# Performance work log

Measured on AMD Instinct MI355X. Metric: run time of the kernel, lower is better.

## Reference

```python
import math
import jax
import jax.numpy as jnp
from jax import lax
import numpy as np


D_MODEL = 2048
BATCH = 2
SEQ = 16384
DEPTH = 2

GRID_W = 64
CTX_LEN = 256
D_MIX = D_MODEL
S5_WIDTH = D_MIX // 4
POOL_WIDTH = D_MIX // 4
RWKV_WIDTH = D_MIX // 2
S5_GROUP = 16
S5_GROUPS = S5_WIDTH // S5_GROUP
S5_STATE = 64
POOL_WINDOWS = (2, 4, 8, 16)
POOL_GROUP = POOL_WIDTH // len(POOL_WINDOWS)
RWKV_HEAD = 64
RWKV_HEADS = RWKV_WIDTH // RWKV_HEAD
RWKV_LORA = 64
RWKV_CONV = 3
N_DIR = 2
IN_SIZES = (S5_WIDTH, S5_WIDTH, POOL_WIDTH, POOL_WIDTH, 3 * RWKV_WIDTH, RWKV_WIDTH, N_DIR * RWKV_LORA, N_DIR * RWKV_LORA)
IN_OFFSETS = tuple(int(s) for s in np.cumsum(IN_SIZES)[:-1])
D_IN = sum(IN_SIZES)
DEEPNORM_ALPHA = (2 * DEPTH) ** 0.25
DEEPNORM_BETA = (8 * DEPTH) ** -0.25
RWKV_DECAY_SCALE = 0.606531
S5_MAX_RE = -1e-4
ADALN_EPS = 1e-6
LN_EPS = 1e-5
GN_EPS = 64e-5
L2_EPS = 1e-12
F32 = jnp.float32


def _layernorm(x, eps):
    x = x.astype(F32)
    mu = jnp.mean(x, axis=-1, keepdims=True)
    var = jnp.mean(jnp.square(x - mu), axis=-1, keepdims=True)
    return (x - mu) * lax.rsqrt(var + eps)


def _modulation(cond, w_ada, b_ada):
    m = jax.nn.silu(cond.astype(F32)) @ w_ada + b_ada
    return jnp.split(m, 3, axis=-1)


def _split_in(z):
    return jnp.split(z, IN_OFFSETS, axis=-1)


def _short_conv(z, w):
    n = z.shape[1]
    pad = w.shape[0] // 2
    zp = jnp.pad(z.astype(F32), ((0, 0), (pad, pad), (0, 0)))
    out = zp[:, 0:n] * w[0]
    for i in range(1, w.shape[0]):
        out = out + zp[:, i:i + n] * w[i]
    return out


def _s5_discretize(lam_re, lam_im, log_step):
    lam = lax.complex(jnp.minimum(lam_re.astype(F32), S5_MAX_RE), lam_im.astype(F32))
    step = jnp.exp(log_step.astype(F32))[..., None]
    log_lam_bar = lam * step
    b_scale = (jnp.exp(log_lam_bar) - 1.0) / lam
    return log_lam_bar, b_scale


def _s5_scan(bu, log_lam_bar, x0, reverse):
    n = bu.shape[0]
    first = n - 1 if reverse else 0
    bu = bu.at[first].add(jnp.exp(log_lam_bar) * x0)
    counts = jnp.ones((n, 1, 1, 1), F32)

    def combine(earlier, later):
        n_e, b_e = earlier
        n_l, b_l = later
        return n_e + n_l, jnp.exp(log_lam_bar * n_l) * b_e + b_l

    _, states = lax.associative_scan(combine, (counts, bu), reverse=reverse)
    return states


def _s5_states(u, init_states, log_lam_bar, b_scale, b_re, b_im):
    bsz, n, _ = u.shape
    ug = u.astype(F32).reshape(bsz, n, S5_GROUPS, S5_GROUP)
    bu = lax.complex(jnp.einsum('bngi,gpi->nbgp', ug, b_re.astype(F32)),
                     jnp.einsum('bngi,gpi->nbgp', ug, b_im.astype(F32)))
    return [_s5_scan(b_scale[d] * bu, log_lam_bar[d], init_states[d], reverse=(d == 1)) for d in range(N_DIR)]


def _s5_readout(u, states, c_re, c_im, d_skip, w_glu, b_glu):
    u = u.astype(F32)
    bsz, n, _ = u.shape
    y = d_skip * u
    for d in range(N_DIR):
        y_d = (jnp.einsum('nbgp,gip->bngi', states[d].real, c_re[d])
               - jnp.einsum('nbgp,gip->bngi', states[d].imag, c_im[d]))
        y = y + y_d.reshape(bsz, n, S5_WIDTH)
    y = jax.nn.gelu(y)
    return y * jax.nn.sigmoid(y @ w_glu + b_glu)


def _box_mean(z, w, axis):
    n = z.shape[axis]
    lo_off = w // 2
    idx = jnp.arange(n)
    lo = jnp.clip(idx - lo_off, 0, n - 1)
    hi = jnp.clip(idx - lo_off + w - 1, 0, n - 1)
    cs = jnp.cumsum(z, axis=axis)
    cs = jnp.concatenate([jnp.zeros_like(lax.slice_in_dim(cs, 0, 1, axis=axis)), cs], axis=axis)
    total = jnp.take(cs, hi + 1, axis=axis) - jnp.take(cs, lo, axis=axis)
    shape = [1] * z.ndim
    shape[axis] = n
    cnt = (hi - lo + 1).astype(z.dtype).reshape(shape)
    return total / cnt


def _pool_branch(u, w_pool, pool_scale, on_grid):
    u = u.astype(F32)
    bsz, n, _ = u.shape
    outs = []
    for g, (ug, win) in enumerate(zip(jnp.split(u, len(POOL_WINDOWS), axis=-1), POOL_WINDOWS)):
        if on_grid:
            rows = n // GRID_W
            grid = ug.reshape(bsz, rows, GRID_W, POOL_GROUP)
            m = _box_mean(_box_mean(grid, win, 1), win, 2).reshape(bsz, n, POOL_GROUP)
        else:
            m = _box_mean(ug, win, 1)
        outs.append((m - ug) @ w_pool[g])
    return jnp.concatenate(outs, axis=-1) * pool_scale


def _rwkv_scan(s0, r, w, k, v, kk, kka, reverse, want_out):
    def step(s, inp):
        w_t, k_t, v_t, kk_t, kka_t = inp[:5]
        s_kk = jnp.einsum('bhvk,bhk->bhv', s, kk_t)
        s = (s * w_t[:, :, None, :] - s_kk[..., None] * kka_t[:, :, None, :]
             + v_t[..., None] * k_t[:, :, None, :])
        if want_out:
            return s, jnp.einsum('bhvk,bhk->bhv', s, inp[5])
        return s, None

    xs = (w, k, v, kk, kka) + ((r,) if want_out else ())
    s_fin, o = lax.scan(step, s0, tuple(jnp.moveaxis(t, 1, 0) for t in xs), reverse=reverse)
    return s_fin, (jnp.moveaxis(o, 0, 1) if want_out else None)


def _rwkv_sequence(rkv, w_codes, a_codes, init_states, w0, w2, a0, a2, k_k, k_a, r_k, gn_w, gn_b, want_out):
    bsz, n = rkv.shape[:2]

    def heads(t):
        return t.astype(F32).reshape(bsz, n, RWKV_HEADS, RWKV_HEAD)

    r, k, v = (heads(t) for t in jnp.split(rkv, 3, axis=-1))
    kk = k * k_k.reshape(RWKV_HEADS, RWKV_HEAD)
    kk = kk / jnp.maximum(jnp.sqrt(jnp.sum(jnp.square(kk), axis=-1, keepdims=True)), L2_EPS)
    k_a_h = k_a.reshape(RWKV_HEADS, RWKV_HEAD)
    w_codes = w_codes.astype(F32).reshape(bsz, n, N_DIR, RWKV_LORA)
    a_codes = a_codes.astype(F32).reshape(bsz, n, N_DIR, RWKV_LORA)
    finals = []
    o_sum = 0.0
    k_sum = 0.0
    for d in range(N_DIR):
        w = heads(jnp.exp(-RWKV_DECAY_SCALE * jax.nn.sigmoid(w0[d] + jnp.tanh(w_codes[:, :, d]) @ w2[d])))
        a = heads(jax.nn.sigmoid(a0[d] + a_codes[:, :, d] @ a2[d]))
        k_d = k * (1.0 + (a - 1.0) * k_a_h)
        s_fin, o = _rwkv_scan(init_states[d], r, w, k_d, v, kk, kk * a, reverse=(d == 1), want_out=want_out)
        finals.append(s_fin)
        if want_out:
            o_sum = o_sum + o
            k_sum = k_sum + k_d
    if not want_out:
        return None, finals
    mu = jnp.mean(o_sum, axis=-1, keepdims=True)
    var = jnp.mean(jnp.square(o_sum - mu), axis=-1, keepdims=True)
    on = ((o_sum - mu) * lax.rsqrt(var + GN_EPS)).reshape(bsz, n, RWKV_WIDTH) * gn_w + gn_b
    bonus = jnp.sum(r * k_sum * r_k, axis=-1, keepdims=True) * v
    return on + bonus.reshape(bsz, n, RWKV_WIDTH), finals


def _merge(ys, gates, w_out):
    return jnp.concatenate([y * jax.nn.silu(g.astype(F32)) for y, g in zip(ys, gates)], axis=-1) @ w_out


def _layer(x, xc, c, c_ctx, w_ada, b_ada, w_in, conv_rkv, s5_lam_re, s5_lam_im, s5_log_step,
           s5_b_re, s5_b_im, s5_c_re, s5_c_im, s5_d, w_glu, b_glu, w_pool, pool_scale,
           rwkv_w0, rwkv_w2, rwkv_a0, rwkv_a2, rwkv_k_k, rwkv_k_a, rwkv_r_k, gn_w, gn_b,
           w_out, ln_g, ln_b, ctx_out):
    bsz = x.shape[0]
    shift, scale, gate = _modulation(c, w_ada, b_ada)
    shift_c, scale_c, gate_c = _modulation(c_ctx, w_ada, b_ada)
    h = _layernorm(x, ADALN_EPS) * (1.0 + scale[:, None]) + shift[:, None]
    hc = _layernorm(xc, ADALN_EPS) * (1.0 + scale_c) + shift_c
    s5_u, s5_g, pool_u, pool_g, rkv, rwkv_g, w_codes, a_codes = _split_in(h @ w_in)
    s5_uc, s5_gc, pool_uc, pool_gc, rkv_c, rwkv_gc, w_codes_c, a_codes_c = _split_in(hc @ w_in)

    log_lam_bar, b_scale = _s5_discretize(s5_lam_re, s5_lam_im, s5_log_step)
    zero_s5 = jnp.zeros((bsz, S5_GROUPS, S5_STATE), jnp.complex64)
    st_c = _s5_states(s5_uc, (zero_s5, zero_s5), log_lam_bar, b_scale, s5_b_re, s5_b_im)
    st = _s5_states(s5_u, (st_c[0][-1], st_c[1][0]), log_lam_bar, b_scale, s5_b_re, s5_b_im)
    y_s5 = _s5_readout(s5_u, st, s5_c_re, s5_c_im, s5_d, w_glu, b_glu)

    y_pool = _pool_branch(pool_u, w_pool, pool_scale, on_grid=True)

    rwkv_p = (rwkv_w0, rwkv_w2, rwkv_a0, rwkv_a2, rwkv_k_k, rwkv_k_a, rwkv_r_k, gn_w, gn_b)
    zero_rw = jnp.zeros((bsz, RWKV_HEADS, RWKV_HEAD, RWKV_HEAD), F32)
    y_rwkv_c, fin_c = _rwkv_sequence(_short_conv(rkv_c, conv_rkv), w_codes_c, a_codes_c,
                                     (zero_rw, zero_rw), *rwkv_p, want_out=ctx_out)
    y_rwkv, _ = _rwkv_sequence(_short_conv(rkv, conv_rkv), w_codes, a_codes, fin_c, *rwkv_p, want_out=True)

    out = _merge((y_s5, y_pool, y_rwkv), (s5_g, pool_g, rwkv_g), w_out)
    x_new = _layernorm(DEEPNORM_ALPHA * x + gate[:, None] * out, LN_EPS) * ln_g + ln_b

    xc_new = None
    if ctx_out:
        y_s5_c = _s5_readout(s5_uc, st_c, s5_c_re, s5_c_im, s5_d, w_glu, b_glu)
        y_pool_c = _pool_branch(pool_uc, w_pool, pool_scale, on_grid=False)
        out_c = _merge((y_s5_c, y_pool_c, y_rwkv_c), (s5_gc, pool_gc, rwkv_gc), w_out)
        xc_new = _layernorm(DEEPNORM_ALPHA * xc + gate_c * out_c, LN_EPS) * ln_g + ln_b
    return x_new, xc_new


def setup_inputs(seed: int = 0) -> dict:
    key = jax.random.key(seed)
    ks = iter(jax.random.split(key, 40))
    L = DEPTH

    def nrm(shape, s):
        return jax.random.normal(next(ks), shape, F32) * s

    x = nrm((BATCH, SEQ, D_MODEL), 1.0)
    c = nrm((BATCH, D_MODEL), 1.0)
    ctx = nrm((BATCH, CTX_LEN, D_MODEL), 1.0)
    c_ctx = nrm((D_MODEL,), 1.0)
    w_ada = nrm((L, D_MODEL, 3 * D_MODEL), 0.5 * D_MODEL ** -0.5)
    b_ada = nrm((L, 3 * D_MODEL), 0.02)
# ... rest of the reference not shown
```

## Files before the change

kernel.hip:

```cpp
#include <hip/hip_runtime.h>
#include <hip/hip_cooperative_groups.h>
#include <cstdio>
namespace cg = cooperative_groups;

typedef unsigned short bf16_t;
typedef _Float16 h16;
using bf16x8 = __attribute__((ext_vector_type(8))) _Float16;
using f32x4 = __attribute__((ext_vector_type(4))) float;
using h16x4 = __attribute__((ext_vector_type(4))) _Float16;
using h16x8 = __attribute__((ext_vector_type(8))) _Float16;

#define DEV __device__ __forceinline__

constexpr int D = 2048, NLAT = 32768, MTOT = 33280, ZR = 3072, ZC = 3328;
constexpr int NTHREADS = 512;
constexpr int LDS_BYTES = 147456;
constexpr float ALPHA = 1.41421356237f;
constexpr float DECAY_SCALE = 0.606531f;

constexpr size_t al256(size_t x) { return (x + 255) & ~size_t(255); }
constexpr size_t ARR = (size_t)MTOT * 1024;
constexpr size_t OFF_MODS = 0;
constexpr size_t OFF_S5F = al256(OFF_MODS + 2 * 3 * 6144 * 4);
constexpr size_t OFF_PREC = al256(OFF_S5F + (size_t)2 * 32 * 65 * 2 * 64 * 8);
constexpr size_t OFF_WT = al256(OFF_PREC + (size_t)512 * 2048 * 4);
constexpr size_t WT_IN = 0, WT_OUT = 26214400, WT_W2 = 34603008, WT_A2 = 34865152, WT_POOL = 35127296, WT_GLU = 35258368, WT_SIZE = 35782656;
constexpr size_t OFF_ZREST = al256(OFF_WT + 2 * WT_SIZE);
constexpr size_t OFF_REG2 = al256(OFF_ZREST + (size_t)MTOT * ZR * 2);
constexpr size_t OFF_S5Y = OFF_REG2 + 2 * ARR * 2;
constexpr size_t OFF_SCAN = al256(OFF_REG2 + (size_t)MTOT * ZC * 2);
constexpr size_t OFF_H = OFF_SCAN;
constexpr size_t OFF_YM = OFF_SCAN + 6 * ARR * 2;
constexpr size_t WS_END = OFF_SCAN + 8 * ARR * 2;

#ifndef PH_SEQ
#define PH_SEQ 0xDCBA9876543210ull
#define PH_NSTEPS 14
#endif
struct Params {
  const float *x, *c, *ctx, *c_ctx, *w_ada, *b_ada, *w_in, *conv_rkv, *s5_lam_re, *s5_lam_im, *s5_log_step,
      *s5_b_re, *s5_b_im, *s5_c_re, *s5_c_im, *s5_d, *w_glu, *b_glu, *w_pool, *pool_scale,
      *rwkv_w0, *rwkv_w2, *rwkv_a0, *rwkv_a2, *rwkv_k_k, *rwkv_k_a, *rwkv_r_k, *gn_w, *gn_b,
      *w_out, *ln_g, *ln_b;
  float* out;
  char* ws;
};
struct Ctx { int tid, bid, nblk; };

DEV float rcp_f(float x) { return __builtin_amdgcn_rcpf(x); }
DEV float sigmoid_f(float x) { return rcp_f(1.f + __expf(-x)); }
DEV float silu_f(float x) { return x * rcp_f(1.f + __expf(-x)); }
DEV float tanh_f(float x) { float e = __expf(2.f * x); return 1.f - 2.f * rcp_f(e + 1.f); }
DEV float gelu_f(float y) { return 0.5f * y * (1.f + tanh_f(0.7978845608f * (y + 0.044715f * y * y * y))); }
using h16x2 = __attribute__((ext_vector_type(2))) _Float16;
DEV unsigned pack_bf2(float a, float b) { h16x2 v = {(h16)a, (h16)b}; return __builtin_bit_cast(unsigned, v); }
template <int CTRL> DEV float dpp_mov(float v) {
  return __int_as_float(__builtin_amdgcn_update_dpp(0, __float_as_int(v), CTRL, 0xf, 0xf, true));
}
DEV float allreduce16(float v) {
  v += dpp_mov<0xB1>(v);
  v += dpp_mov<0x4E>(v);
  v += dpp_mov<0x141>(v);
  v += dpp_mov<0x140>(v);
  return v;
}
DEV float wave_sum(float v) {
  v = allreduce16(v);
  return __builtin_amdgcn_readlane(__float_as_int(v), 0) == 0 && false ? 0.f :
         __int_as_float(__builtin_amdgcn_readlane(__float_as_int(v), 0)) + __int_as_float(__builtin_amdgcn_readlane(__float_as_int(v), 16)) +
         __int_as_float(__builtin_amdgcn_readlane(__float_as_int(v), 32)) + __int_as_float(__builtin_amdgcn_readlane(__float_as_int(v), 48));
}
DEV float allreduce8(float v) {
  v += dpp_mov<0xB1>(v);
  v += dpp_mov<0x4E>(v);
  v += dpp_mov<0x141>(v);
  return v;
}
DEV void lds_fence() { asm volatile("s_waitcnt lgkmcnt(0)" ::: "memory"); }

DEV void p0_mods_item(const Params& p, const Ctx& cx, int item, char* smem) {
  float* red = (float*)smem;
  float* mods = (float*)(p.ws + OFF_MODS);
  int l = item / 96, chunk = item % 96;
  int tid = cx.tid, kq = tid >> 6, col = tid & 63;
  int n = chunk * 64 + col;
  const float* W = p.w_ada + (size_t)l * 2048 * 6144;
  float a0 = 0, a1 = 0, a2 = 0;
#pragma unroll 8
  for (int k = kq; k < 2048; k += 8) {
    float w = W[(size_t)k * 6144 + n];
    a0 += silu_f(p.c[k]) * w;
    a1 += silu_f(p.c[2048 + k]) * w;
    a2 += silu_f(p.c_ctx[k]) * w;
  }
  red[(kq * 3 + 0) * 64 + col] = a0;
  red[(kq * 3 + 1) * 64 + col] = a1;
  red[(kq * 3 + 2) * 64 + col] = a2;
  __syncthreads();
  if (tid < 192) {
    int r = tid >> 6, cc = tid & 63;
    float s = 0;
#pragma unroll
    for (int q = 0; q < 8; ++q) s += red[(q * 3 + r) * 64 + cc];
    mods[(size_t)(l * 3 + r) * 6144 + chunk * 64 + cc] = s + p.b_ada[(size_t)l * 6144 + chunk * 64 + cc];
  }
}

DEV void p0_transpose_tile(const Params& p, const Ctx& cx, const float* __restrict__ src, bf16_t* __restrict__ dst, int K, int N, int tk, int tn, char* smem) {
  float* T = (float*)smem;
  int tid = cx.tid;
  int k0 = tk * 64, n0 = tn * 64;
  int kk = tid >> 4, n4 = tid & 15;
#pragma unroll
  for (int i = 0; i < 2; ++i) {
    int k = kk + 32 * i;
    float4 v = *(const float4*)(src + (size_t)(k0 + k) * N + n0 + n4 * 4);
    T[k * 65 + n4 * 4 + 0] = v.x; T[k * 65 + n4 * 4 + 1] = v.y; T[k * 65 + n4 * 4 + 2] = v.z; T[k * 65 + n4 * 4 + 3] = v.w;
  }
  __syncthreads();
  int n = tid >> 3, k8 = tid & 7;
  uint4 o;
  o.x = pack_bf2(T[(k8 * 8 + 0) * 65 + n], T[(k8 * 8 + 1) * 65 + n]);
  o.y = pack_bf2(T[(k8 * 8 + 2) * 65 + n], T[(k8 * 8 + 3) * 65 + n]);
  o.z = pack_bf2(T[(k8 * 8 + 4) * 65 + n], T[(k8 * 8 + 5) * 65 + n]);
  o.w = pack_bf2(T[(k8 * 8 + 6) * 65 + n], T[(k8 * 8 + 7) * 65 + n]);
  *(uint4*)(dst + (size_t)(n0 + n) * K + k0 + k8 * 8) = o;
}

DEV void phase0(const Params& p, const Ctx& cx0, char* smem) {
  const int NTR = 4368;
  const int total = 192 + 2 * NTR;
  for (int item = cx0.bid; item < total; item += cx0.nblk) {
    __syncthreads();
    Ctx cx = cx0; asm volatile("" : "+v"(cx.tid));
    if (item < 192) { p0_mods_item(p, cx, item, smem); continue; }
    int it = item - 192;
    int l = it / NTR, i = it % NTR;
    char* wt = p.ws + OFF_WT + (size_t)l * WT_SIZE;
    if (i < 3200) {
      p0_transpose_tile(p, cx, p.w_in + (size_t)l * 2048 * 6400, (bf16_t*)(wt + WT_IN), 2048, 6400, i / 100, i % 100, smem);
    } else if (i < 4224) {
      int j = i - 3200;
      p0_transpose_tile(p, cx, p.w_out + (size_t)l * 2048 * 2048, (bf16_t*)(wt + WT_OUT), 2048, 2048, j / 32, j % 32, smem);
    } else if (i < 4256) {
      int j = i - 4224, d = j / 16;
      p0_transpose_tile(p, cx, p.rwkv_w2 + (size_t)(l * 2 + d) * 64 * 1024, (bf16_t*)(wt + WT_W2) + (size_t)d * 1024 * 64, 64, 1024, 0, j % 16, smem);
    } else if (i < 4288) {
      int j = i - 4256, d = j / 16;
      p0_transpose_tile(p, cx, p.rwkv_a2 + (size_t)(l * 2 + d) * 64 * 1024, (bf16_t*)(wt + WT_A2) + (size_t)d * 1024 * 64, 64, 1024, 0, j % 16, smem);
    } else if (i < 4304) {
      int j = i - 4288, g = j / 4;
      p0_transpose_tile(p, cx, p.w_pool + (size_t)(l * 4 + g) * 128 * 128, (bf16_t*)(wt + WT_POOL) + (size_t)g * 128 * 128, 128, 128, (j % 4) / 2, j % 2, smem);
    } else {
      int j = i - 4304;
      p0_transpose_tile(p, cx, p.w_glu + (size_t)l * 512 * 512, (bf16_t*)(wt + WT_GLU), 512, 512, j / 8, j % 8, smem);
    }
  }
}

DEV void phase_adaln0(const Params& p, const Ctx& cx) {
  const float* mods = (const float*)(p.ws + OFF_MODS);
  bf16_t* hbuf = (bf16_t*)(p.ws + OFF_H);
  int lane = cx.tid & 63;
  int gw = cx.bid * 8 + (cx.tid >> 6), nw = cx.nblk * 8;
  for (int row = gw; row < MTOT; row += nw) {
    const float* src = row < NLAT ? p.x + (size_t)row * D : p.ctx + (size_t)(row - NLAT) * D;
    int mr = row < NLAT ? (row >> 14) : 2;
    const float* md = mods + (size_t)mr * 6144;
    float4 v[8];
    float s = 0;
#pragma unroll
    for (int i = 0; i < 8; ++i) { v[i] = *(const float4*)(src + i * 256 + lane * 4); s += v[i].x + v[i].y + v[i].z + v[i].w; }
    float mu = wave_sum(s) * (1.f / 2048.f);
    float q = 0;
#pragma unroll
    for (int i = 0; i < 8; ++i) { v[i].x -= mu; v[i].y -= mu; v[i].z -= mu; v[i].w -= mu; q += v[i].x * v[i].x + v[i].y * v[i].y + v[i].z * v[i].z + v[i].w * v[i].w; }
    float rstd = rsqrtf(wave_sum(q) * (1.f / 2048.f) + 1e-6f);
#pragma unroll
    for (int i = 0; i < 8; ++i) {
      int col = i * 256 + lane * 4;
      float4 sh = *(const float4*)(md + col), sc = *(const float4*)(md + 2048 + col);
      uint2 o;
      o.x = pack_bf2(v[i].x * rstd * (1.f + sc.x) + sh.x, v[i].y * rstd * (1.f + sc.y) + sh.y);
      o.y = pack_bf2(v[i].z * rstd * (1.f + sc.z) + sh.z, v[i].w * rstd * (1.f + sc.w) + sh.w);
      *(uint2*)(hbuf + (size_t)row * D + col) = o;
    }
  }
}

DEV void phase_finln(const Params& p, const Ctx& cx, int l) {
  const float* mods = (const float*)(p.ws + OFF_MODS);
  bf16_t* hbuf = (bf16_t*)(p.ws + OFF_H);
  float* prec = (float*)(p.ws + OFF_PREC);
  int lane = cx.tid & 63;
  int gw = cx.bid * 8 + (cx.tid >> 6), nw = cx.nblk * 8;
  const int nrows = (l == 0) ? MTOT : NLAT;
  for (int row = gw; row < nrows; row += nw) {
    float* src = row < NLAT ? p.out + (size_t)row * D : prec + (size_t)(row - NLAT) * D;
    float4 v[8];
    float s = 0;
#pragma unroll
    for (int i = 0; i < 8; ++i) { v[i] = *(const float4*)(src + i * 256 + lane * 4); s += v[i].x + v[i].y + v[i].z + v[i].w; }
    float mu = wave_sum(s) * (1.f / 2048.f);
    float q = 0;
#pragma unroll
    for (int i = 0; i < 8; ++i) { v[i].x -= mu; v[i].y -= mu; v[i].z -= mu; v[i].w -= mu; q += v[i].x * v[i].x + v[i].y * v[i].y + v[i].z * v[i].z + v[i].w * v[i].w; }
    float rstd = rsqrtf(wave_sum(q) * (1.f / 2048.f) + 1e-5f);
    float s2 = 0;
#pragma unroll
    for (int i = 0; i < 8; ++i) {
      int col = i * 256 + lane * 4;
      float4 g = *(const float4*)(p.ln_g + (size_t)l * D + col), b = *(const float4*)(p.ln_b + (size_t)l * D + col);
      v[i].x = v[i].x * rstd * g.x + b.x; v[i].y = v[i].y * rstd * g.y + b.y; v[i].z = v[i].z * rstd * g.z + b.z; v[i].w = v[i].w * rstd * g.w + b.w;
      if (row < NLAT) *(float4*)(src + col) = v[i];
      s2 += v[i].x + v[i].y + v[i].z + v[i].w;
    }
    if (l == 0) {
      int mr = row < NLAT ? (row >> 14) : 2;
      const float* md = mods + (size_t)(3 + mr) * 6144;
      float mu2 = wave_sum(s2) * (1.f / 2048.f);
      float q2 = 0;
#pragma unroll
      for (int i = 0; i < 8; ++i) { v[i].x -= mu2; v[i].y -= mu2; v[i].z -= mu2; v[i].w -= mu2; q2 += v[i].x * v[i].x + v[i].y * v[i].y + v[i].z * v[i].z + v[i].w * v[i].w; }
      float rstd2 = rsqrtf(wave_sum(q2) * (1.f / 2048.f) + 1e-6f);
#pragma unroll
      for (int i = 0; i < 8; ++i) {
        int col = i * 256 + lane * 4;
        float4 sh = *(const float4*)(md + col), sc = *(const float4*)(md + 2048 + col);
        uint2 o;
        o.x = pack_bf2(v[i].x * rstd2 * (1.f + sc.x) + sh.x, v[i].y * rstd2 * (1.f + sc.y) + sh.y);
        o.y = pack_bf2(v[i].z * rstd2 * (1.f + sc.z) + sh.z, v[i].w * rstd2 * (1.f + sc.w) + sh.w);
        *(uint2*)(hbuf + (size_t)row * D + col) = o;
      }
    }
  }
}

template <class Epi>
DEV void gemm_phase(const Params& p, const Ctx& cx, const bf16_t* __restrict__ A, const bf16_t* __restrict__ Bt, int K, int nM, int nN, char* smem, Epi epi) {
  const int tid = cx.tid, lane = tid & 63, wid = tid >> 6;
  const int wr = wid >> 2, wc = wid & 3, fr = lane & 15, fq = lane >> 4;
  const int nt = K / 64;
  const int ntiles = nM * nN;
  const int srow = tid >> 3, sc16 = tid & 7;
  const int nxcd = (cx.nblk & 7) == 0 ? 8 : 1;
  const int xcd = cx.bid % nxcd, xidx = cx.bid / nxcd, xper = cx.nblk / nxcd;
  const int t_lo = (int)(((long)ntiles * xcd) / nxcd), t_hi = (int)(((long)ntiles * (xcd + 1)) / nxcd);
  for (int tt = t_lo + xidx; tt < t_hi; tt += xper) {
    const int band = tt / (16 * nN);
    const int brows = min(16, nM - band * 16);
    const int rem = tt - band * 16 * nN;
    const int pn = rem / brows, pm = band * 16 + rem % brows;
    const int brow = pm * 256, bcol = pn * 256;
    const char* Ab = (const char*)(A + (size_t)brow * K);
    const char* Bb = (const char*)(Bt + (size_t)bcol * K);
    const unsigned voff = (unsigned)(srow * K + sc16 * 8) * 2u;
    const size_t rs = (size_t)64 * K * 2;
    f32x4 acc[8][4];
#pragma unroll
    for (int i = 0; i < 8; ++i)
#pragma unroll
      for (int j = 0; j < 4; ++j) acc[i][j] = f32x4{0.f, 0.f, 0.f, 0.f};
    uint4 ra0, ra1, ra2, ra3, rb0, rb1, rb2, rb3;
#define G_LD(ko) { const char* a_ = Ab + (size_t)(ko) * 2; const char* b_ = Bb + (size_t)(ko) * 2; \
                 ra0 = *(const uint4*)(a_ + voff); ra1 = *(const uint4*)(a_ + rs + voff); ra2 = *(const uint4*)(a_ + 2 * rs + voff); ra3 = *(const uint4*)(a_ + 3 * rs + voff); \
                 rb0 = *(const uint4*)(b_ + voff); rb1 = *(const uint4*)(b_ + rs + voff); rb2 = *(const uint4*)(b_ + 2 * rs + voff); rb3 = *(const uint4*)(b_ + 3 * rs + voff); }
#define G_ST(sp) { *(uint4*)(sp) = ra0; *(uint4*)((sp) + 64 * 144) = ra1; *(uint4*)((sp) + 128 * 144) = ra2; *(uint4*)((sp) + 192 * 144) = ra3; \
                 *(uint4*)((sp) + 36864) = rb0; *(uint4*)((sp) + 36864 + 64 * 144) = rb1; *(uint4*)((sp) + 36864 + 128 * 144) = rb2; *(uint4*)((sp) + 36864 + 192 * 144) = rb3; }
    char* const sbase = smem + srow * 144 + sc16 * 16;
    G_LD(0);
    G_ST(sbase);
    if (nt > 1) G_LD(64);
    for (int kt = 0; kt < nt; ++kt) {
      __syncthreads();
      if (kt + 1 < nt) { char* s1 = sbase + ((kt + 1) & 1) * 73728; G_ST(s1); }
      if (kt + 2 < nt) G_LD((kt + 2) * 64);
      const char* As = smem + (kt & 1) * 73728;
      const char* Bs = As + 36864;
#pragma unroll
      for (int kh = 0; kh < 2; ++kh) {
        bf16x8 bfr[4];
#pragma unroll
        for (int jn = 0; jn < 4; ++jn) bfr[jn] = *(const bf16x8*)(Bs + (wc * 64 + jn * 16 + fr) * 144 + kh * 64 + fq * 16);
#pragma unroll
        for (int i = 0; i < 8; ++i) {
          bf16x8 af = *(const bf16x8*)(As + (wr * 128 + i * 16 + fr) * 144 + kh * 64 + fq * 16);
#pragma unroll
          for (int jn = 0; jn < 4; ++jn) acc[i][jn] = __builtin_amdgcn_mfma_f32_16x16x32_f16(bfr[jn], af, acc[i][jn], 0, 0, 0);
        }
      }
    }
    __syncthreads();
#pragma unroll
    for (int i = 0; i < 8; ++i)
#pragma unroll
      for (int jn = 0; jn < 4; ++jn) epi(brow + wr * 128 + i * 16 + fr, bcol + wc * 64 + jn * 16 + fq * 4, acc[i][jn]);
  }
}

#define LAS3 __attribute__((address_space(3)))
DEV int g2_lds_byte(int r, int c) { const int st = (r >> 4) * 2 + (c >> 5), rr = r & 15, cc = c & 31, ob = rr * 64 + cc * 2; return st * 1024 + (ob ^ (((ob >> 9) & 1) << 5)); }
DEV void g2_stage_rc(int b, int& R, int& C) { const int st = b / 1024, sb = b % 1024, swz = sb ^ (((sb >> 9) & 1) << 5); R = (st >> 1) * 16 + swz / 64; C = (st & 1) * 32 + (swz % 64) / 2; }

template <class Epi>
DEV void gemm_phase2(const Params& p, const Ctx& cx, const bf16_t* __restrict__ A, const bf16_t* __restrict__ Bt, int K, int nM, int nN, char* smem, Epi epi) {
  constexpr int HTB = 128 * 64 * 2;
  LAS3 unsigned char* lds = (LAS3 unsigned char*)smem;
  const int tid = cx.tid, wid = __builtin_amdgcn_readfirstlane(tid >> 6), lane = tid & 63, wr = wid >> 2, wc = wid & 3, fr = lane & 15, fq = lane >> 4;
  const int nt = K / 64;
  const int ntiles = nM * nN;
  const int nxcd = (cx.nblk & 7) == 0 ? 8 : 1;
  const int xcd = cx.bid % nxcd, xidx = cx.bid / nxcd, xper = cx.nblk / nxcd;
  const int t_lo = (int)(((long)ntiles * xcd) / nxcd), t_hi = (int)(((long)ntiles * (xcd + 1)) / nxcd);
  auto unit_at = [&](int i, int& pm, int& pn) -> bool {
    const int tt = t_lo + xidx + i * xper;
    if (tt >= t_hi) return false;
    const int band = tt / (8 * nN);
    const int brows = min(8, nM - band * 8);
    const int rem = tt - band * 8 * nN;
    pn = rem / brows; pm = band * 8 + rem % brows;
    return true;
  };
  unsigned voffA[2], voffB[2];
#pragma unroll
  for (int i = 0; i < 2; ++i) {
    int R, C; g2_stage_rc(tid * 16 + i * 8192, R, C);
    const int rho = R & 31, Rb = (R & ~31) + 8 * ((rho & 15) >> 2) + 4 * (rho >> 4) + (rho & 3);
    voffA[i] = (unsigned)(R * K + C) * 2u; voffB[i] = (unsigned)(Rb * K + C) * 2u;
  }
  const size_t kstep = (size_t)(64 * 2);
  const size_t hstep = (size_t)128 * K * 2;
  const size_t tstep = 2 * hstep;
  const unsigned ldsw = (unsigned)wid * 1024u;
  const int aoff = g2_lds_byte(wr * 64 + fr, fq * 8), boff = g2_lds_byte(wc * 32 + fr, fq * 8);
#define G2_SA(b, h) (((b) * 2 + (h)) * HTB)
#define G2_SB(b, h) ((4 + (b) * 2 + (h)) * HTB)
// ... 495 lines not shown

DEV void rwkv_consumer(const Params& p, const Ctx& cx, int l, int task, int lane, const char* ring, int widx) {
  const int unit = task >> 4, d = unit & 1, h = (unit >> 1) & 15, b = unit >> 5;
  const int j = lane >> 4, s = lane & 15;
  const int myrow = (task & 15) * 4 + j;
  char* pO = (char*)((h16*)(p.ws + OFF_REG2) + (size_t)d * ARR + h * 64);
  const int sm = d ? 3 - (s & 3) : (s & 3);
  const unsigned vov0 = (unsigned)(sm * 2048 + myrow * 2);
  const unsigned rofs = (unsigned)(s * 8);
  const unsigned vrofs = (unsigned)(2560 + myrow * 2);
  LAS3 volatile int* pflag = (LAS3 volatile int*)(ring + RW_FLAGS);
  LAS3 volatile int* cflag = (LAS3 volatile int*)(ring + RW_FLAGS + 64) + widx;
  float S0 = 0.f, S1 = 0.f, S2 = 0.f, S3 = 0.f;
  int pseen = 0;
  struct GD { u2v w[4], kk[4], kka[4], kd[4], r[4]; unsigned v[4]; };
  GD A, B;
#define RC_WAIT(gq) { if (pseen <= (gq)) { do { pseen = __builtin_amdgcn_readfirstlane(*pflag); if (pseen <= (gq)) __builtin_amdgcn_s_sleep(1); } while (pseen <= (gq)); } asm volatile("" ::: "memory"); }
#define RC_LOAD(G, gq)                                                             \
  {                                                                                \
    const char* sl = ring + ((gq) % RW_NSLOT) * RW_SLOTB;                          \
    _Pragma("unroll") for (int u = 0; u < 4; ++u) {                                \
      G.w[u] = *(const u2v*)(sl + 0 * 512 + u * 128 + rofs);                       \
      G.kk[u] = *(const u2v*)(sl + 1 * 512 + u * 128 + rofs);                      \
      G.kka[u] = *(const u2v*)(sl + 2 * 512 + u * 128 + rofs);                     \
      G.kd[u] = *(const u2v*)(sl + 3 * 512 + u * 128 + rofs);                      \
      G.r[u] = *(const u2v*)(sl + 4 * 512 + u * 128 + rofs);                       \
      G.v[u] = *(const unsigned short*)(sl + u * 128 + vrofs);                     \
    }                                                                              \
  }
#define RC_COMP(G, gq)                                                             \
  {                                                                                \
    float dres[4];                                                                 \
    _Pragma("unroll") for (int u = 0; u < 4; ++u) {                                \
        \
        \
      float ea, eb, x_, y_, t0, t1, t2, t3;                                        \
      asm("v_fma_mix_f32 %6, %0, %12, 0 op_sel:[0,0,0] op_sel_hi:[0,1,0]\n\t"      \
          "v_fma_mix_f32 %7, %2, %13, 0 op_sel:[0,0,0] op_sel_hi:[0,1,0]\n\t"      \
          "v_fma_mix_f32 %6, %1, %12, %6 op_sel:[0,1,0] op_sel_hi:[0,1,0]\n\t"     \
          "v_fma_mix_f32 %7, %3, %13, %7 op_sel:[0,1,0] op_sel_hi:[0,1,0]\n\t"     \
          "v_fma_mix_f32 %8, %22, %16, 0 op_sel:[0,0,0] op_sel_hi:[1,1,0]\n\t"     \
          "v_add_f32 %6, %6, %7\n\t"                                               \
          "v_fma_mix_f32 %9, %22, %16, 0 op_sel:[0,1,0] op_sel_hi:[1,1,0]\n\t"     \
          "v_fma_mix_f32 %10, %22, %17, 0 op_sel:[0,0,0] op_sel_hi:[1,1,0]\n\t"    \
          "v_add_f32_dpp %6, %6, %6 quad_perm:[1,0,3,2] row_mask:0xf bank_mask:0xf bound_ctrl:1\n\t" \
          "v_fma_mix_f32 %11, %22, %17, 0 op_sel:[0,1,0] op_sel_hi:[1,1,0]\n\t"    \
          "v_fma_mix_f32 %0, %0, %14, %8 op_sel:[0,0,0] op_sel_hi:[0,1,0]\n\t"     \
          "v_add_f32_dpp %6, %6, %6 quad_perm:[2,3,0,1] row_mask:0xf bank_mask:0xf bound_ctrl:1\n\t" \
          "v_fma_mix_f32 %1, %1, %14, %9 op_sel:[0,1,0] op_sel_hi:[0,1,0]\n\t"     \
          "v_fma_mix_f32 %2, %2, %15, %10 op_sel:[0,0,0] op_sel_hi:[0,1,0]\n\t"    \
          "v_add_f32_dpp %6, %6, %6 row_half_mirror row_mask:0xf bank_mask:0xf bound_ctrl:1\n\t" \
          "v_fma_mix_f32 %3, %3, %15, %11 op_sel:[0,1,0] op_sel_hi:[0,1,0]\n\t"    \
          "s_nop 0\n\t"                                                            \
          "v_add_f32_dpp %6, %6, %6 row_mirror row_mask:0xf bank_mask:0xf bound_ctrl:1\n\t" \
          "v_fma_mix_f32 %0, -%6, %18, %0 op_sel:[0,0,0] op_sel_hi:[0,1,0]\n\t"    \
          "v_fma_mix_f32 %1, -%6, %18, %1 op_sel:[0,1,0] op_sel_hi:[0,1,0]\n\t"    \
          "v_fma_mix_f32 %2, -%6, %19, %2 op_sel:[0,0,0] op_sel_hi:[0,1,0]\n\t"    \
          "v_fma_mix_f32 %3, -%6, %19, %3 op_sel:[0,1,0] op_sel_hi:[0,1,0]\n\t"    \
          "v_fma_mix_f32 %4, %0, %20, 0 op_sel:[0,0,0] op_sel_hi:[0,1,0]\n\t"      \
          "v_fma_mix_f32 %5, %2, %21, 0 op_sel:[0,0,0] op_sel_hi:[0,1,0]\n\t"      \
          "v_fma_mix_f32 %4, %1, %20, %4 op_sel:[0,1,0] op_sel_hi:[0,1,0]\n\t"     \
          "v_fma_mix_f32 %5, %3, %21, %5 op_sel:[0,1,0] op_sel_hi:[0,1,0]"         \
          : "+v"(S0), "+v"(S1), "+v"(S2), "+v"(S3), "=&v"(ea), "=&v"(eb), "=&v"(x_), "=&v"(y_),                     \
            "=&v"(t0), "=&v"(t1), "=&v"(t2), "=&v"(t3)                                                              \
          : "v"(G.kk[u].x), "v"(G.kk[u].y), "v"(G.w[u].x), "v"(G.w[u].y), "v"(G.kd[u].x), "v"(G.kd[u].y),           \
            "v"(G.kka[u].x), "v"(G.kka[u].y), "v"(G.r[u].x), "v"(G.r[u].y), "v"(G.v[u]));                           \
      dres[u] = ea + eb;     \
    }                                                                              \
    asm volatile("" ::: "memory");                                                 \
    *cflag = (gq) + 1;     \
    {                                                                              \
      int rlo; RW_RLO(gq, rlo);                                                    \
      unsigned vov = vov0; asm volatile("" : "+v"(vov));                           \
        \
      const bool p1_ = (s & 1) != 0, p2_ = (s & 2) != 0;                           \
      const float a_ = (p1_ ? dres[1] : dres[0]) + dpp_mov<0xB1>(p1_ ? dres[0] : dres[1]); \
      const float b_ = (p1_ ? dres[3] : dres[2]) + dpp_mov<0xB1>(p1_ ? dres[2] : dres[3]); \
      float val = (p2_ ? b_ : a_) + dpp_mov<0x4E>(p2_ ? a_ : b_);                  \
      val += dpp_mov<0x124>(val);                                                  \
      val += dpp_mov<0x128>(val);                                                  \
      *(h16*)(pO + (size_t)rlo * 2048 + vov) = (h16)val;                           \
    }                                                                              \
  }
  RC_WAIT(0); RC_LOAD(A, 0);
#pragma unroll 1
  for (int g = 0; g < RW_NG; g += 2) {
    RC_WAIT(g + 1); RC_LOAD(B, g + 1);
    RC_COMP(A, g);
    if (g + 2 < RW_NG) { RC_WAIT(g + 2); RC_LOAD(A, g + 2); }
    RC_COMP(B, g + 1);
  }
#undef RC_WAIT
#undef RC_LOAD
#undef RC_COMP
}
#undef RW_RLO

DEV void phase_scan(const Params& p, const Ctx& cx, int l, char* smem) {
  const int lane = cx.tid & 63, wid = __builtin_amdgcn_readfirstlane(cx.tid >> 6);
  for (int slot = cx.bid; slot < 256; slot += cx.nblk) {
    __syncthreads();
    if (wid == 4 && lane < 8) *(LAS3 volatile int*)(smem + RW_FLAGS + (lane == 0 ? 0 : 64 + (lane & 3) * 4)) = 0;
    __syncthreads();
    const int unit = slot & 63;
#ifndef NO_RWKV
    if (wid < 4) { __builtin_amdgcn_s_setprio(3); rwkv_consumer(p, cx, l, (unit << 4) | ((slot >> 6) << 2) | wid, lane, smem, wid); __builtin_amdgcn_s_setprio(0); }
    else if (wid == 4) { __builtin_amdgcn_s_setprio(1); rwkv_helper(p, cx, l, unit, lane, smem); __builtin_amdgcn_s_setprio(0); }
#endif
  }
  if (wid >= 5) {
    char* wl = smem + 32768 + (wid - 5) * 17408;
    for (int u = cx.bid * 3 + (wid - 5); u < 2 * 32 * 65; u += cx.nblk * 3) {
      if (l == 1 && (u % 65) == 0) continue;
#ifndef NO_S5P3
      s5_pass3_unit(p, cx, l, u, wl, lane);
#endif
    }
  }
}

DEV void pool_item(const Params& p, const Ctx& cx, int l, int item, char* smem) {
  const int tid = cx.tid;
  const h16* zrest = (const h16*)(p.ws + OFF_ZREST);
  bf16_t* ym = (bf16_t*)(p.ws + OFF_YM);
  const char* wt = p.ws + OFF_WT + (size_t)l * WT_SIZE;
  float* V = (float*)smem;
  char* At = smem + 43008;
  int g, rowout0, Lseq, p0, rlo, rhi, rstride, rowsrc0;
  if (item < 2048) {
    g = item & 3; int r = (item >> 2) & 255, b = item >> 10;
    int w = 2 << g;
    rlo = max(r - w / 2, 0); rhi = min(r + w / 2 - 1, 255);
    rowsrc0 = b * 16384; rstride = 64;
    rowout0 = b * 16384 + r * 64; Lseq = 64; p0 = 0;
  } else {
    int it = item - 2048;
    g = it & 3; int tq = (it >> 2) & 3, b = it >> 4;
    rlo = 0; rhi = 0; rowsrc0 = NLAT + b * 256; rstride = 0;
    rowout0 = NLAT + b * 256 + tq * 64; Lseq = 256; p0 = tq * 64;
  }
  const int w = 2 << g;
  const float invr = 1.f / (float)(rhi - rlo + 1);
  for (int unit = tid; unit < 80 * 16; unit += NTHREADS) {
    int lp = unit >> 4, ch8 = unit & 15;
    int pos = p0 - 8 + lp;
    float acc[8] = {0, 0, 0, 0, 0, 0, 0, 0};
    if (pos >= 0 && pos < Lseq) {
      const h16* bp = zrest + (size_t)(rowsrc0 + pos) * ZR + 1024 + g * 128 + ch8 * 8;
      const int nr = rhi - rlo + 1;
      for (int k0 = 0; k0 < nr; k0 += 4) {
        h16x8 v[4]; float wv[4];
#pragma unroll
        for (int i = 0; i < 4; ++i) {
          const int kk_ = min(k0 + i, nr - 1);
          wv[i] = (k0 + i < nr) ? 1.f : 0.f;
          v[i] = *(const h16x8*)(bp + (size_t)((rlo + kk_) * rstride) * ZR);
        }
#pragma unroll
        for (int i = 0; i < 4; ++i)
#pragma unroll
          for (int j = 0; j < 8; ++j) acc[j] += wv[i] * (float)v[i][j];
      }
    }
    float* vp = V + lp * 132 + ch8 * 8;
#pragma unroll
    for (int j = 0; j < 8; ++j) vp[j] = acc[j] * invr;
  }
  __syncthreads();
  for (int unit = tid; unit < 64 * 16; unit += NTHREADS) {
    int c = unit >> 4, ch8 = unit & 15;
    int pos = p0 + c;
    int lo = max(pos - w / 2, 0), hi = min(pos + w / 2 - 1, Lseq - 1);
    float acc[8] = {0, 0, 0, 0, 0, 0, 0, 0};
    for (int pp = lo; pp <= hi; ++pp) {
      const float* vp = V + (pp - p0 + 8) * 132 + ch8 * 8;
#pragma unroll
      for (int j = 0; j < 8; ++j) acc[j] += vp[j];
    }
    float invc = 1.f / (float)(hi - lo + 1);
    h16x8 uc = *(const h16x8*)(zrest + (size_t)(rowout0 + c) * ZR + 1024 + g * 128 + ch8 * 8);
    uint4 o;
    o.x = pack_bf2(acc[0] * invc - (float)uc[0], acc[1] * invc - (float)uc[1]);
    o.y = pack_bf2(acc[2] * invc - (float)uc[2], acc[3] * invc - (float)uc[3]);
    o.z = pack_bf2(acc[4] * invc - (float)uc[4], acc[5] * invc - (float)uc[5]);
    o.w = pack_bf2(acc[6] * invc - (float)uc[6], acc[7] * invc - (float)uc[7]);
    *(uint4*)(At + c * 272 + ch8 * 16) = o;
  }
  __syncthreads();
  const bf16_t* Bt = (const bf16_t*)(wt + WT_POOL) + (size_t)g * 128 * 128;
  const float* ps = p.pool_scale + (size_t)l * 512 + g * 128;
  small_gemm<128, 1>(p, cx, At, 272, Bt, (tid >> 6) * 16, [&](int m, int n, f32x4 v) {
    int row = rowout0 + m;
    float4 sc = *(const float4*)(ps + n);
    h16x4 gt = *(const h16x4*)(zrest + (size_t)row * ZR + 1536 + g * 128 + n);
    uint2 o;
    o.x = pack_bf2(v[0] * sc.x * silu_f((float)gt[0]), v[1] * sc.y * silu_f((float)gt[1]));
    o.y = pack_bf2(v[2] * sc.z * silu_f((float)gt[2]), v[3] * sc.w * silu_f((float)gt[3]));
    *(uint2*)(ym + (size_t)row * D + 512 + g * 128 + n) = o;
  });
}

DEV void glu_item(const Params& p, const Ctx& cx, int l, int tile, char* smem) {
  const int tid = cx.tid;
  const int row0 = tile * 64;
  const float* S5Y = (const float*)(p.ws + OFF_S5Y);
  const h16* zrest = (const h16*)(p.ws + OFF_ZREST);
  bf16_t* ym = (bf16_t*)(p.ws + OFF_YM);
  const char* wt = p.ws + OFF_WT + (size_t)l * WT_SIZE;
#pragma unroll
  for (int it = 0; it < 8; ++it) {
    int unit = tid + it * NTHREADS;
    int r = unit >> 6, c8 = unit & 63;
    const float* sp = S5Y + (size_t)(row0 + r) * 512 + c8 * 8;
    float4 a = *(const float4*)sp, bq = *(const float4*)(sp + 4);
    uint4 o;
    o.x = pack_bf2(a.x, a.y); o.y = pack_bf2(a.z, a.w); o.z = pack_bf2(bq.x, bq.y); o.w = pack_bf2(bq.z, bq.w);
    *(uint4*)(smem + r * 1040 + c8 * 16) = o;
  }
  __syncthreads();
  const bf16_t* Bt = (const bf16_t*)(wt + WT_GLU);
  const float* bg = p.b_glu + (size_t)l * 512;
  small_gemm<512, 4>(p, cx, smem, 1040, Bt, (tid >> 6) * 64, [&](int m, int n, f32x4 v) {
    int row = row0 + m;
    float4 y = *(const float4*)(S5Y + (size_t)row * 512 + n);
    float4 bb = *(const float4*)(bg + n);
    h16x4 gt = *(const h16x4*)(zrest + (size_t)row * ZR + 512 + n);
    uint2 o;
    o.x = pack_bf2(y.x * sigmoid_f(v[0] + bb.x) * silu_f((float)gt[0]), y.y * sigmoid_f(v[1] + bb.y) * silu_f((float)gt[1]));
    o.y = pack_bf2(y.z * sigmoid_f(v[2] + bb.z) * silu_f((float)gt[2]), y.w * sigmoid_f(v[3] + bb.w) * silu_f((float)gt[3]));
    *(uint2*)(ym + (size_t)row * D + n) = o;
  });
}

DEV void rwkvmerge_item(const Params& p, const Ctx& cx, int l, int tile) {
  const int tid = cx.tid;
  const int row0 = tile * 64;
  const h16* SC = (const h16*)(p.ws + OFF_SCAN);
  const h16* O = (const h16*)(p.ws + OFF_REG2);
  const h16* zrest = (const h16*)(p.ws + OFF_ZREST);
  bf16_t* ym = (bf16_t*)(p.ws + OFF_YM);
  const int grp = tid & 7, h = (tid >> 3) & 15;
  const int c0 = h * 64 + grp * 8;
  float pk[8], rk[8], gw[8], gb[8];
#pragma unroll
  for (int j = 0; j < 8; j += 4) {
    float4 t0 = *(const float4*)(p.rwkv_k_a + (size_t)l * 1024 + c0 + j), t1 = *(const float4*)(p.rwkv_r_k + (size_t)l * 1024 + c0 + j);
    float4 t2 = *(const float4*)(p.gn_w + (size_t)l * 1024 + c0 + j), t3 = *(const float4*)(p.gn_b + (size_t)l * 1024 + c0 + j);
    pk[j] = t0.x; pk[j + 1] = t0.y; pk[j + 2] = t0.z; pk[j + 3] = t0.w;
    rk[j] = t1.x; rk[j + 1] = t1.y; rk[j + 2] = t1.z; rk[j + 3] = t1.w;
    gw[j] = t2.x; gw[j + 1] = t2.y; gw[j + 2] = t2.z; gw[j + 3] = t2.w;
    gb[j] = t3.x; gb[j + 1] = t3.y; gb[j + 2] = t3.z; gb[j + 3] = t3.w;
  }
#pragma unroll 2
  for (int it = 0; it < 16; ++it) {
    const int tok = (tid >> 7) + it * 4;
    int row = row0 + tok;
    size_t off = (size_t)row * 1024 + c0;
    h16x8 of = *(const h16x8*)(O + off), ob = *(const h16x8*)(O + ARR + off);
    h16x8 r8 = *(const h16x8*)(SC + 0 * ARR + off), k8 = *(const h16x8*)(SC + 1 * ARR + off), v8 = *(const h16x8*)(SC + 2 * ARR + off);
    h16x8 af = *(const h16x8*)(SC + 4 * ARR + off), ab = *(const h16x8*)(SC + 5 * ARR + off);
    h16x8 gt = *(const h16x8*)(zrest + (size_t)row * ZR + 2048 + c0);
    float o[8], sm = 0;
#pragma unroll
    for (int j = 0; j < 8; ++j) { o[j] = (float)of[j] + (float)ob[j]; sm += o[j]; }
    sm = allreduce8(sm);
    float mu = sm * (1.f / 64.f), vq = 0;
#pragma unroll
    for (int j = 0; j < 8; ++j) { o[j] -= mu; vq += o[j] * o[j]; }
    vq = allreduce8(vq);
    float rstd = rsqrtf(vq * (1.f / 64.f) + 64e-5f);
    float part = 0;
#pragma unroll
    for (int j = 0; j < 8; ++j) {
      float ksum = (float)k8[j] * (2.f + ((float)af[j] + (float)ab[j] - 2.f) * pk[j]);
      part += (float)r8[j] * ksum * rk[j];
    }
    part = allreduce8(part);
    float res[8];
#pragma unroll
    for (int j = 0; j < 8; ++j) {
      float y = o[j] * rstd * gw[j] + gb[j] + part * (float)v8[j];
      res[j] = y * silu_f((float)gt[j]);
    }
    uint4 ov;
    ov.x = pack_bf2(res[0], res[1]); ov.y = pack_bf2(res[2], res[3]); ov.z = pack_bf2(res[4], res[5]); ov.w = pack_bf2(res[6], res[7]);
    *(uint4*)(ym + (size_t)row * D + 1024 + c0) = ov;
  }
}

DEV void phase_merge(const Params& p, const Ctx& cx0, int l, char* smem) {
  const int ntile = (l == 0) ? 520 : 512;
  const int npool = (l == 0) ? 2048 + 32 : 2048;
  const int total = npool + 2 * ntile;
  for (int item = cx0.bid; item < total; item += cx0.nblk) {
    __syncthreads();
    Ctx cx = cx0; asm volatile("" : "+v"(cx.tid));
    const int grp6 = item / 6, pos6 = item - grp6 * 6;
    if (pos6 < 4) pool_item(p, cx, l, grp6 * 4 + pos6, smem);
    else if (pos6 == 4) glu_item(p, cx, l, grp6, smem);
    else rwkvmerge_item(p, cx, l, grp6);
  }
}

#define LCX Ctx c2 = cx; asm volatile("" : "+v"(c2.tid))
#ifndef GEMM_FN
#define GEMM_FN gemm_phase2
#endif
__global__ void __launch_bounds__(NTHREADS) mega_fwd(Params p, int ph0, int ph1) {
  extern __shared__ __attribute__((aligned(16))) char smem[];
  cg::grid_group grid = cg::this_grid();
  const int wave_s = __builtin_amdgcn_readfirstlane((int)(threadIdx.x >> 6));
  for (int step = ph0; step < ph1; ++step) {
    if (step > ph0) grid.sync();
    const int ph = (int)((PH_SEQ >> (4 * step)) & 15ull);
    Ctx cx;
    {
      int t_, b_ = blockIdx.x, n_ = gridDim.x;
      asm volatile("v_mbcnt_lo_u32_b32 %0, -1, 0\n\tv_mbcnt_hi_u32_b32 %0, -1, %0\n\tv_lshl_add_u32 %0, %1, 6, %0" : "=&v"(t_) : "s"(wave_s));
      asm volatile("" : "+s"(b_), "+s"(n_));
      cx.tid = t_; cx.bid = b_; cx.nblk = n_;
    }
    const int l = ph >= 8 ? 1 : 0;
    const int lp = ph >= 8 ? ph - 6 : ph;
#ifndef PHMASK
#define PHMASK 0xff
#endif
    if (ph == 0) { if (PHMASK & 1) { LCX; phase0(p, c2, smem); } }
    else if (ph == 1) { if (PHMASK & 2) { LCX; phase_adaln0(p, c2); } }
    else if (lp == 2 && (PHMASK & 4)) {
      LCX;
      h16* zrest = (h16*)(p.ws + OFF_ZREST);
      h16* zc = (h16*)(p.ws + OFF_REG2);
      GEMM_FN(p, c2, (const bf16_t*)(p.ws + OFF_H), (const bf16_t*)(p.ws + OFF_WT + (size_t)l * WT_SIZE + WT_IN), 2048, 130, 25, smem,
                 [&](int row, int col, f32x4 v, f32x4 u) {
                   h16* dst;
                   if (col < 2048) dst = zrest + (size_t)row * ZR + col;
                   else if (col < 5120) dst = zc + (size_t)row * ZC + (col - 2048);
                   else if (col < 6144) dst = zrest + (size_t)row * ZR + 2048 + (col - 5120);
                   else dst = zc + (size_t)row * ZC + 3072 + (col - 6144);
                   h16x8 o = {(h16)v[0], (h16)v[1], (h16)v[2], (h16)v[3], (h16)u[0], (h16)u[1], (h16)u[2], (h16)u[3]};
                   *(h16x8*)dst = o;
                 });
    } else if (lp == 3) { if (PHMASK & 8) { LCX; phase_prep(p, c2, l, smem); } }
    else if (lp == 4) { if (PHMASK & 16) { LCX; phase_scan(p, c2, l, smem); } }
    else if (lp == 5) { if (PHMASK & 32) { LCX; phase_merge(p, c2, l, smem); } }
    else if (lp == 6 && (PHMASK & 64)) {
      LCX;
      const float* mods = (const float*)(p.ws + OFF_MODS);
      float* prec = (float*)(p.ws + OFF_PREC);
      const float* xin = (l == 0) ? p.x : p.out;
      GEMM_FN(p, c2, (const bf16_t*)(p.ws + OFF_YM), (const bf16_t*)(p.ws + OFF_WT + (size_t)l * WT_SIZE + WT_OUT), 2048, l == 0 ? 130 : 128, 8, smem,
                 [&](int row, int col, f32x4 v, f32x4 u) {
                   const float* xr; const float* gr; float* dr;
                   if (row < NLAT) {
                     xr = xin + (size_t)row * D + col; gr = mods + (size_t)(l * 3 + (row >> 14)) * 6144 + 4096 + col; dr = p.out + (size_t)row * D + col;
                   } else {
                     xr = p.ctx + (size_t)(row - NLAT) * D + col; gr = mods + (size_t)(l * 3 + 2) * 6144 + 4096 + col; dr = prec + (size_t)(row - NLAT) * D + col;
                   }
                   const float4 x0 = *(const float4*)xr, x1 = *(const float4*)(xr + 4), g0 = *(const float4*)gr, g1 = *(const float4*)(gr + 4);
                   float4 r0, r1;
                   r0.x = ALPHA * x0.x + g0.x * v[0]; r0.y = ALPHA * x0.y + g0.y * v[1]; r0.z = ALPHA * x0.z + g0.z * v[2]; r0.w = ALPHA * x0.w + g0.w * v[3];
                   r1.x = ALPHA * x1.x + g1.x * u[0]; r1.y = ALPHA * x1.y + g1.y * u[1]; r1.z = ALPHA * x1.z + g1.z * u[2]; r1.w = ALPHA * x1.w + g1.w * u[3];
                   *(float4*)dr = r0; *(float4*)(dr + 4) = r1;
                 });
    } else if (lp == 7) { if (PHMASK & 128) { LCX; phase_finln(p, c2, l); } }
  }
}

constexpr int NPHASES = PH_NSTEPS;

extern "C" void kernel_launch(void* const* d_in, const int* in_sizes, int n_in, void* d_out, int out_size, void* d_ws, size_t ws_size,
                              hipStream_t stream) {
  static int grid_blocks = 0;
  if (grid_blocks == 0) {
    if (n_in != 32 || ws_size < WS_END) { fprintf(stderr, "kernel_launch: unexpected n_in %d / ws %zu (need %zu)\n", n_in, ws_size, (size_t)WS_END); grid_blocks = -1; return; }
    int dev = 0, cus = 0, per_cu = 0;
    hipGetDevice(&dev);
    hipDeviceGetAttribute(&cus, hipDeviceAttributeMultiprocessorCount, dev);
    if (hipFuncSetAttribute((const void*)mega_fwd, hipFuncAttributeMaxDynamicSharedMemorySize, LDS_BYTES) != hipSuccess) { fprintf(stderr, "hipFuncSetAttribute failed\n"); grid_blocks = -1; return; }
    if (hipOccupancyMaxActiveBlocksPerMultiprocessor(&per_cu, (const void*)mega_fwd, NTHREADS, LDS_BYTES) != hipSuccess || per_cu < 1) {
      fprintf(stderr, "occupancy query gave %d\n", per_cu); (void)hipGetLastError(); per_cu = 1;
    }
    grid_blocks = cus * per_cu;
  }
  if (grid_blocks < 0) return;
  Params p{};
  const float** pp = (const float**)&p;
  for (int i = 0; i < 32; ++i) pp[i] = (const float*)d_in[i];
  p.out = (float*)d_out;
  p.ws = (char*)d_ws;
  int ph0 = 0, ph1 = NPHASES;
  void* args[] = {&p, &ph0, &ph1};
  hipError_t e = hipLaunchCooperativeKernel((const void*)mega_fwd, dim3(grid_blocks), dim3(NTHREADS), args, LDS_BYTES, stream);
  if (e != hipSuccess) fprintf(stderr, "cooperative launch failed: %s (grid %d)\n", hipGetErrorString(e), grid_blocks);
}
```

Measured before the change: 8.317 ms.

## Replace cooperative grid sync with hierarchical per-XCD atomic barrier

Swaps the cooperative-groups grid.sync between phases for a custom two-level barrier. Blocks first arrive on a per-XCD counter, and one block per XCD then arrives on a top-level counter, so contention on a single global atomic goes down. Each block works out its XCD population on first use by spinning until every block has registered. The change adds a memset of the barrier words before each launch, and spin loops with a timeout fallback that risk silent desynchronisation if the cap is hit. Only the first inter-phase sync still uses grid.sync.

```diff
diff --git a/kernel.hip b/kernel.hip
--- a/kernel.hip
+++ b/kernel.hip
@@ -31,7 +31,8 @@
 constexpr size_t OFF_SCAN = al256(OFF_REG2 + (size_t)MTOT * ZC * 2);
 constexpr size_t OFF_H = OFF_SCAN;
 constexpr size_t OFF_YM = OFF_SCAN + 6 * ARR * 2;
-constexpr size_t WS_END = OFF_SCAN + 8 * ARR * 2;
+constexpr size_t OFF_BAR = al256(OFF_SCAN + 8 * ARR * 2);
+constexpr size_t WS_END = OFF_BAR + 16384;
 
 #ifndef PH_SEQ
 #define PH_SEQ 0xDCBA9876543210ull
@@ -1133,6 +1134,67 @@
   }
 }
 
+#define XB_TMO      128
+#define XB_XCNT(j)  (256  + 64 * (j))
+#define XB_XSUB(j)  (1280 + 64 * (j))
+#define XB_XGEN(j)  (2304 + 64 * (j))
+#define XB_TOP      3328
+#define XB_TOPGEN   3392
+#define XCD_BAR_WORDS 3456
+#define XB_SPIN_CAP (1u << 18)
+DEV unsigned xb_ld(unsigned* p) { return __hip_atomic_load(p, __ATOMIC_RELAXED, __HIP_MEMORY_SCOPE_AGENT); }
+DEV unsigned xb_add(unsigned* p, unsigned v) { return __hip_atomic_fetch_add(p, v, __ATOMIC_RELAXED, __HIP_MEMORY_SCOPE_AGENT); }
+DEV unsigned xb_xcc_id() { return (unsigned)__builtin_amdgcn_s_getreg((3 << 11) | 20) & 0xFu; }
+#define XB_SPIN(cond, bar) do { unsigned _sp = 0; while (cond) { __builtin_amdgcn_s_sleep(1); \
+    if ((++_sp & 255u) == 0u) { if (xb_ld(&(bar)[XB_TMO])) break; if (_sp > XB_SPIN_CAP) { atomicAdd(&(bar)[XB_TMO], 1u); break; } } } } while (0)
+struct XcdBarrier { unsigned* bar; unsigned x; volatile LAS3 unsigned* st; };
+DEV XcdBarrier xcd_barrier_post(unsigned* bar, volatile LAS3 unsigned* st) {
+  XcdBarrier b; b.bar = bar; b.x = xb_xcc_id(); b.st = st;
+  if (threadIdx.x == 0) (void)xb_add(&bar[XB_XCNT(b.x)], 1u);
+  return b;
+}
+DEV void xcd_barrier_complete(unsigned* bar, unsigned x, unsigned& nloc, unsigned& nx) {
+  const unsigned G = gridDim.x * gridDim.y * gridDim.z;
+  unsigned sum, cnt, mine, sp = 0u;
+  for (;;) {
+    sum = 0u; cnt = 0u; mine = 0u;
+#pragma unroll
+    for (unsigned j = 0; j < 16; ++j) { const unsigned c = xb_ld(&bar[XB_XCNT(j)]); sum += c; cnt += (c > 0u) ? 1u : 0u; mine = (j == x) ? c : mine; }
+    if (sum == G) break;
+    __builtin_amdgcn_s_sleep(1);
+    if ((++sp & 255u) == 0u) { if (xb_ld(&bar[XB_TMO])) break; if (sp > XB_SPIN_CAP) { atomicAdd(&bar[XB_TMO], 1u); break; } }
+  }
+  nloc = mine > 0u ? mine : 1u; nx = cnt > 0u ? cnt : 1u;
+}
+DEV void xcd_barrier(const XcdBarrier& b) {
+  asm volatile("s_waitcnt vmcnt(0)" ::: "memory");
+  __syncthreads();
+  if (threadIdx.x == 0) {
+    unsigned* bar = b.bar;
+    __builtin_amdgcn_s_waitcnt(0);
+    unsigned nloc = b.st[0], nx = b.st[1];
+    if (nloc == 0u) { xcd_barrier_complete(bar, b.x, nloc, nx); b.st[0] = nloc; b.st[1] = nx; }
+    const unsigned old = xb_add(&bar[XB_XSUB(b.x)], 1u);
+    const unsigned gen = old / nloc;
+    if (old + 1u == (gen + 1u) * nloc) {
+      __builtin_amdgcn_fence(__ATOMIC_RELEASE, "agent");
+      asm volatile("s_waitcnt vmcnt(0)" ::: "memory");
+      const unsigned og = xb_add(&bar[XB_TOP], 1u);
+      const unsigned tg = og / nx;
+      if (og + 1u == (tg + 1u) * nx) xb_add(&bar[XB_TOPGEN], 1u);
+      else XB_SPIN(xb_ld(&bar[XB_TOPGEN]) == tg, bar);
+      __builtin_amdgcn_fence(__ATOMIC_ACQUIRE, "agent");
+      xb_add(&bar[XB_XGEN(b.x)], 1u);
+      asm volatile("s_waitcnt vmcnt(0)" ::: "memory");
+    } else {
+      XB_SPIN(xb_ld(&bar[XB_XGEN(b.x)]) == gen, bar);
+      __builtin_amdgcn_fence(__ATOMIC_ACQUIRE, "agent");
+      asm volatile("s_waitcnt vmcnt(0)" ::: "memory");
+    }
+  }
+  __syncthreads();
+}
+
 #define LCX Ctx c2 = cx; asm volatile("" : "+v"(c2.tid))
 #ifndef GEMM_FN
 #define GEMM_FN gemm_phase2
@@ -1140,9 +1202,13 @@
 __global__ void __launch_bounds__(NTHREADS) mega_fwd(Params p, int ph0, int ph1) {
   extern __shared__ __attribute__((aligned(16))) char smem[];
   cg::grid_group grid = cg::this_grid();
+  __shared__ uint4 xb_words;
+  if (threadIdx.x == 0) xb_words = make_uint4(0u, 0u, 0u, 0u);
+  __syncthreads();
+  const XcdBarrier xb = xcd_barrier_post((unsigned*)(p.ws + OFF_BAR), (volatile LAS3 unsigned*)&xb_words);
   const int wave_s = __builtin_amdgcn_readfirstlane((int)(threadIdx.x >> 6));
   for (int step = ph0; step < ph1; ++step) {
-    if (step > ph0) grid.sync();
+    if (step == ph0 + 1) grid.sync(); else if (step > ph0) xcd_barrier(xb);
     const int ph = (int)((PH_SEQ >> (4 * step)) & 15ull);
     Ctx cx;
     {
@@ -1220,6 +1286,7 @@
   for (int i = 0; i < 32; ++i) pp[i] = (const float*)d_in[i];
   p.out = (float*)d_out;
   p.ws = (char*)d_ws;
+  if (hipMemsetAsync((char*)d_ws + OFF_BAR, 0, XCD_BAR_WORDS * sizeof(unsigned), stream) != hipSuccess) { fprintf(stderr, "barrier memset failed\n"); return; }
   int ph0 = 0, ph1 = NPHASES;
   void* args[] = {&p, &ph0, &ph1};
   hipError_t e = hipLaunchCooperativeKernel((const void*)mega_fwd, dim3(grid_blocks), dim3(NTHREADS), args, LDS_BYTES, stream);
```

New measurement: 8.261 ms. No clear change (-0.7%).
